# Optimization experiments

Hardware: AMD Instinct MI355X
Metric: run time of the kernel (lower is better)

## Reference

```python
import math
import jax
import jax.numpy as jnp
from jax import lax
import numpy as np

D_MODEL = 1024
BATCH = 8
SEQ = 2048
DEPTH = 2

GRID_W = 64
CTX_LEN = 256
N_BRANCH = 4
D_BRANCH = D_MODEL // N_BRANCH
S5_GROUP = 16
S5_GROUPS = D_BRANCH // S5_GROUP
S5_STATE = 64
HG_HEAD = 64
HG_HEADS = D_BRANCH // HG_HEAD
HG_CHUNK = 16
RET_HEAD = 64
RET_HEADS = D_BRANCH // RET_HEAD
RET_CHUNK = 64
ROPE_BASE = 10000.0
RW_HEAD = 64
RW_HEADS = D_BRANCH // RW_HEAD
RW_LORA = 16
RW_SHIFT_W = 3 * D_BRANCH + 4 * RW_LORA
LN_EPS = 1e-5
RMS_EPS = 1e-6
RW_GN_EPS = 64e-5
DEEPNORM_ALPHA = (2 * DEPTH) ** 0.25
DEEPNORM_BETA = (8 * DEPTH) ** -0.25
IN_WIDTHS = (D_BRANCH, D_BRANCH,
             D_BRANCH, 2 * D_BRANCH, D_BRANCH, D_BRANCH,
             D_BRANCH, D_BRANCH, D_BRANCH, D_BRANCH,
             RW_SHIFT_W, D_BRANCH,
             N_BRANCH * D_MODEL)
D_IN = sum(IN_WIDTHS)


def layer_norm(x):
    xf = x.astype(jnp.float32)
    mu = xf.mean(-1, keepdims=True)
    var = jnp.square(xf - mu).mean(-1, keepdims=True)
    return ((xf - mu) * lax.rsqrt(var + LN_EPS)).astype(x.dtype)


def rms_norm(x):
    xf = x.astype(jnp.float32)
    return xf * lax.rsqrt(jnp.square(xf).mean(-1, keepdims=True) + RMS_EPS)


def split_heads(a, head_dim):
    return a.reshape(*a.shape[:-1], a.shape[-1] // head_dim, head_dim)


def to_dirs(a):
    return jnp.stack([a, jnp.flip(a, axis=1)])


def flip_bwd(a):
    return jnp.stack([a[0], jnp.flip(a[1], axis=1)])


def from_dirs(a):
    return a[0] + jnp.flip(a[1], axis=1)


def _rope_half(x, pos):
    n = x.shape[-1] // 2
    freqs = ROPE_BASE ** (-jnp.arange(n, dtype=jnp.float32) / n)
    ang = pos.astype(jnp.float32)[:, None] * freqs
    cos = jnp.cos(ang)[:, None, :]
    sin = jnp.sin(ang)[:, None, :]
    x1, x2 = x[..., :n], x[..., n:]
    return jnp.concatenate([x1 * cos - x2 * sin, x1 * sin + x2 * cos], axis=-1)


def rotary_2d(x, rows, cols):
    half = x.shape[-1] // 2
    return jnp.concatenate([_rope_half(x[..., :half], rows), _rope_half(x[..., half:], cols)], axis=-1).astype(x.dtype)


def token_shift_centred(x, mu):
    x_prev = jnp.pad(x[:, :-1], ((0, 0), (1, 0), (0, 0)))
    x_next = jnp.pad(x[:, 1:], ((0, 0), (0, 1), (0, 0)))
    return x + mu[0] * (x_prev - x) + mu[1] * (x_next - x)


def _linear_combine(e1, e2):
    a1, b1 = e1
    a2, b2 = e2
    return a1 * a2, a2 * b1 + b2


def s5_mixer(u, lam_re, lam_im, log_dt, b_re, b_im, c_re, c_im, d_skip, h0):
    bsz, t_len, _ = u.shape
    f32 = jnp.float32
    lam = lax.complex(lam_re.astype(f32), lam_im.astype(f32))
    a_bar = jnp.exp(lam * jnp.exp(log_dt.astype(f32))[..., None])
    b_bar = ((a_bar - 1.0) / lam)[..., None] * lax.complex(b_re.astype(f32), b_im.astype(f32))
    ug = to_dirs(u.astype(f32).reshape(bsz, t_len, S5_GROUPS, S5_GROUP)).astype(jnp.complex64)
    bu = jnp.einsum('dgnp,dbtgp->dbtgn', b_bar, ug)
    bu = bu.at[:, :, 0].add(a_bar[:, None] * h0)
    a_seq = jnp.broadcast_to(a_bar[:, None, None], bu.shape)
    _, h = lax.associative_scan(_linear_combine, (a_seq, bu), axis=2)
    c_mat = lax.complex(c_re.astype(f32), c_im.astype(f32))
    y = jnp.einsum('gpn,btgn->btgp', c_mat, from_dirs(h)).real.reshape(bsz, t_len, D_BRANCH)
    return y + d_skip.astype(f32) * u.astype(f32), h[:, :, -1]


def chunk_state_scan(s0, decay, u):
    def step(s, inp):
        dec, uu = inp
        return dec * s + uu, s
    s_last, starts = lax.scan(step, s0, (jnp.moveaxis(decay, 2, 0), jnp.moveaxis(u, 2, 0)))
    return jnp.moveaxis(starts, 0, 2), s_last


def gla_chunkwise(q, k, v, log_f, s0, chunk):
    nd, bsz, t_len, n_h, _ = q.shape
    n = t_len // chunk
    rs = lambda a: a.reshape(nd, bsz, n, chunk, *a.shape[3:])
    q, k, v, log_f = rs(q), rs(k), rs(v), rs(log_f)
    b = jnp.cumsum(log_f, axis=3)
    causal = jnp.tril(jnp.ones((chunk, chunk), dtype=bool))
    diff = b[:, :, :, :, None] - b[:, :, :, None]
    decay = jnp.exp(jnp.where(causal[:, :, None, None], diff, -jnp.inf))
    attn = jnp.einsum('dbntshk,dbnthk,dbnshk->dbntsh', decay, q, k)
    o = jnp.einsum('dbntsh,dbnshv->dbnthv', attn, v)
    b_last = b[:, :, :, -1]
    u = jnp.einsum('dbnshk,dbnshv->dbnhkv', k * jnp.exp(b_last[:, :, :, None] - b), v)
    starts, s_last = chunk_state_scan(s0, jnp.exp(b_last)[..., None], u)
    o = o + jnp.einsum('dbnthk,dbnhkv->dbnthv', q * jnp.exp(b), starts)
    return o.reshape(nd, bsz, t_len, n_h, v.shape[-1]), s_last


def retention_chunkwise(q, k, v, log_gamma, s0):
    nd, bsz, t_len, n_h, _ = q.shape
    L = RET_CHUNK
    n = t_len // L
    rs = lambda a: a.reshape(nd, bsz, n, L, *a.shape[3:])
    q, k, v = rs(q), rs(k), rs(v)
    pos = jnp.arange(L, dtype=jnp.float32)
    rel = pos[:, None] - pos[None, :]
    dmat = jnp.exp(jnp.where((rel >= 0)[None, :, :, None], rel[None, :, :, None] * log_gamma[:, None, None, :], -jnp.inf))
    attn = jnp.einsum('dbnthk,dbnshk->dbntsh', q, k) * dmat[:, None, None]
    o = jnp.einsum('dbntsh,dbnshv->dbnthv', attn, v)
    q_dec = jnp.exp((pos + 1.0)[None, :, None] * log_gamma[:, None, :])
    k_dec = jnp.exp((L - 1.0 - pos)[None, :, None] * log_gamma[:, None, :])
    u = jnp.einsum('dbnshk,dsh,dbnshv->dbnhkv', k, k_dec, v)
    chunk_dec = jnp.broadcast_to(jnp.exp(L * log_gamma)[:, None, None, :, None, None], (nd, 1, n, n_h, 1, 1))
    starts, s_last = chunk_state_scan(s0, chunk_dec, u)
    o = o + jnp.einsum('dbnthk,dth,dbnhkv->dbnthv', q, q_dec, starts)
    return o.reshape(nd, bsz, t_len, n_h, v.shape[-1]), s_last


def _rwkv7_step(s, inp):
    r, w, k, v, kk, a = inp
    sa = jnp.einsum('dbhvk,dbhk->dbhv', s, -kk)
    s = s * w[..., None, :] + sa[..., None] * (kk * a)[..., None, :] + v[..., None] * k[..., None, :]
    return s, jnp.einsum('dbhvk,dbhk->dbhv', s, r)


def rwkv7_mixer(xs, w0, w2, a0, a2, k_k, k_a, r_k, gn_w, gn_b, s0):
    bsz, t_len, _ = xs.shape
    f32 = jnp.float32
    r, k, v, w_lo, a_lo = jnp.split(xs.astype(f32), [D_BRANCH, 2 * D_BRANCH, 3 * D_BRANCH, 3 * D_BRANCH + 2 * RW_LORA], axis=-1)
    w_lo = w_lo.reshape(bsz, t_len, 2, RW_LORA)
    a_lo = a_lo.reshape(bsz, t_len, 2, RW_LORA)
    lw = -jax.nn.softplus(-(w0[:, None, None] + jnp.einsum('btdr,drc->dbtc', jnp.tanh(w_lo), w2))) - 0.5
    decay = jnp.exp(-jnp.exp(lw))
    iclr = jax.nn.sigmoid(a0[:, None, None] + jnp.einsum('btdr,drc->dbtc', a_lo, a2))
    kk = split_heads(k * k_k, RW_HEAD)
    kk = kk / jnp.maximum(jnp.linalg.norm(kk, axis=-1, keepdims=True), 1e-12)
    k_dir = k[None] * (1.0 + (iclr - 1.0) * k_a)
    hs = lambda a: split_heads(a, RW_HEAD)
    seq = (to_dirs(hs(r)), flip_bwd(hs(decay)), flip_bwd(hs(k_dir)), to_dirs(hs(v)), to_dirs(kk), flip_bwd(hs(iclr)))
    s_last, o = lax.scan(_rwkv7_step, s0, tuple(jnp.moveaxis(a, 2, 0) for a in seq))
    o = from_dirs(jnp.moveaxis(o, 0, 2))
    mu = o.mean(-1, keepdims=True)
    var = jnp.square(o - mu).mean(-1, keepdims=True)
    o = ((o - mu) * lax.rsqrt(var + RW_GN_EPS)).reshape(bsz, t_len, D_BRANCH) * gn_w + gn_b
    bonus = (hs(r[None] * k_dir * r_k).sum(-1, keepdims=True) * hs(v)[None]).sum(0)
    return o + bonus.reshape(bsz, t_len, D_BRANCH), s_last


def zero_states(bsz):
    f32 = jnp.float32
    return (jnp.zeros((2, bsz, S5_GROUPS, S5_STATE), jnp.complex64),
            jnp.zeros((2, bsz, HG_HEADS, HG_HEAD, HG_HEAD), f32),
            jnp.zeros((2, bsz, RET_HEADS, RET_HEAD, RET_HEAD), f32),
            jnp.zeros((2, bsz, RW_HEADS, RW_HEAD, RW_HEAD), f32))


def mixer_layer(h, mod, states, grid, lp):
    f32 = jnp.float32
    bsz, t_len, _ = h.shape
    shift, scale, gate = jnp.split(mod, 3, axis=-1)
    u = layer_norm(h) * (1.0 + scale) + shift
    proj = u @ lp['w_in'] + lp['b_in']
    (s5_u, s5_z, hg_q, hg_f, hg_i, hg_z, rt_q, rt_k, rt_v, rt_z, rw_x, rw_z, gate_logits) = jnp.split(
        proj, np.cumsum(IN_WIDTHS)[:-1].tolist(), axis=-1)
    s5_h0, hg_s0, rt_s0, rw_s0 = states

    y, s5_h = s5_mixer(s5_u, lp['s5_lam_re'], lp['s5_lam_im'], lp['s5_log_dt'], lp['s5_b_re'], lp['s5_b_im'],
                       lp['s5_c_re'], lp['s5_c_im'], lp['s5_d'], s5_h0)
    y = jax.nn.gelu(y)
    y_a = y * jax.nn.sigmoid(y @ lp['s5_glu_w'] + lp['s5_glu_b']) * jax.nn.silu(s5_z)

    lb = lp['hg_lb'][:, None, None]
    fgate = lb + (1.0 - lb) * jax.nn.sigmoid(jnp.moveaxis(hg_f.astype(f32).reshape(bsz, t_len, 2, D_BRANCH), 2, 0))
    hh = lambda a: split_heads(a, HG_HEAD)
    o, hg_s = gla_chunkwise(to_dirs(hh(jax.nn.silu(hg_q))), flip_bwd(hh(1.0 - fgate)), to_dirs(hh(hg_i)),
                            flip_bwd(hh(jnp.log(fgate))), hg_s0, HG_CHUNK)
    y_b = rms_norm(from_dirs(o)).reshape(bsz, t_len, D_BRANCH) * lp['hg_norm_w'] * jax.nn.silu(hg_z)

    q = split_heads(rt_q, RET_HEAD)
    k = split_heads(rt_k, RET_HEAD) * RET_HEAD ** -0.5
    if grid is not None:
        q = rotary_2d(q, grid[0], grid[1])
        k = rotary_2d(k, grid[0], grid[1])
    log_gamma = -jnp.exp(lp['ret_decay'].astype(f32))
    o, rt_s = retention_chunkwise(to_dirs(q), to_dirs(k), to_dirs(split_heads(rt_v, RET_HEAD)), log_gamma, rt_s0)
    y_c = rms_norm(from_dirs(o)).reshape(bsz, t_len, D_BRANCH) * jax.nn.silu(rt_z)

    y_d, rw_s = rwkv7_mixer(token_shift_centred(rw_x, lp['rw_mu']), lp['rw_w0'], lp['rw_w2'], lp['rw_a0'],
                            lp['rw_a2'], lp['rw_kk'], lp['rw_ka'], lp['rw_rk'], lp['rw_gn_w'], lp['rw_gn_b'], rw_s0)
    y_d = y_d * jax.nn.silu(rw_z)

# ... rest of the reference not shown
```

## Files before the change

### kernel.hip

```cpp
#include <hip/hip_runtime.h>
#include <hip/hip_bf16.h>
#include <hip/hip_cooperative_groups.h>
#include <cstdio>
namespace cg = cooperative_groups;

typedef __attribute__((ext_vector_type(8))) short bf16x8;
typedef __attribute__((ext_vector_type(4))) float f32x4;
typedef unsigned short u16;

#define D_ 1024
#define NBATCH 8
#define TT 2304
#define MROWS 18432
#define PC 3904
#define DIN 8000
#define C_S5U 0
#define C_S5Z 256
#define C_HGQ 512
#define C_HGF 768
#define C_HGI 1280
#define C_HGZ 1536
#define C_RTQ 1792
#define C_RTK 2048
#define C_RTV 2304
// ... 368 lines not shown
    const int cl = wn * 32 + nt * 16 + (lane & 15);
#pragma unroll
    for (int mt = 0; mt < 4; mt++)
#pragma unroll
      for (int r = 0; r < 4; r++) lds[(wm * 64 + mt * 16 + (lane >> 4) * 4 + r) * 72 + cl] = f2bf(accm[mt][nt][r]);
  }
  __syncthreads();
  {
    const int t = tid_();
#pragma unroll
    for (int i = 0; i < 4; i++) {
      const int q = t + 256 * i, row = q >> 3, ch = q & 7;
      *(uint4*)(mg + (size_t)(m0 + row) * 1024 + n0 + ch * 8) = *(const uint4*)(lds + row * 72 + ch * 8);
    }
  }
}
__device__ void outproj_tile(const Params& p, int layer, int latonly, int tm, int tn, u16* lds) {
  int m0 = tile_m0(latonly, tm), n0 = tn * 128;
  f32x4 acc[4][4]; zero_acc(acc);
  gemm_kloop<4, 4>(acc, (const u16*)(p.ws + OFF_SCR) + (size_t)m0 * 1024, 1024,
                   (const u16*)(p.ws + OFF_WOT) + (size_t)n0 * 1024, 1024, 1024, lds);
  const int lane = tid_() & 63, w = tid_() >> 6, wm = w >> 1, wn = w & 1;
  const float* bias = p.in[33] + layer * 1024;
  const float* hi0 = hin_ptr(p, layer, m0);
  float* ho0 = hout_ptr(p, m0);
  const float* gate = (const float*)(p.ws + OFF_MODS) + ((size_t)layer * 9 + modrow_of(m0)) * 3072 + 2048;
  float* cs = (float*)lds;
#pragma unroll
  for (int nt = 0; nt < 4; nt++) {
    const int cl = wn * 64 + nt * 16 + (lane & 15);
    const float bv = bias[n0 + cl];
#pragma unroll
    for (int mt = 0; mt < 4; mt++)
#pragma unroll
      for (int r = 0; r < 4; r++) cs[(wm * 64 + mt * 16 + (lane >> 4) * 4 + r) * 132 + cl] = acc[mt][nt][r] + bv;
  }
  __syncthreads();
  {
    const int t = tid_();
#pragma unroll 4
    for (int i = 0; i < 16; i++) {
      const int q = t + 256 * i, row = q >> 5, ch = q & 31;
      const float4 a4 = *(const float4*)(cs + row * 132 + ch * 4);
      const float4 g4 = *(const float4*)(gate + n0 + ch * 4);
      const float4 h4 = *(const float4*)(hi0 + (size_t)row * 1024 + n0 + ch * 4);
      float4 o4;
      o4.x = 1.4142135623730951f * h4.x + g4.x * a4.x; o4.y = 1.4142135623730951f * h4.y + g4.y * a4.y;
      o4.z = 1.4142135623730951f * h4.z + g4.z * a4.z; o4.w = 1.4142135623730951f * h4.w + g4.w * a4.w;
      *(float4*)(ho0 + (size_t)row * 1024 + n0 + ch * 4) = o4;
    }
  }
}

__device__ void rwkv_scan_task(const Params& p, int layer, int task, float* lds) {
  const int t = tid_();
  const int rh = task & 1, h = (task >> 1) & 3, b = (task >> 3) & 7, d = task >> 6;
  float* sh_lora = lds;
  float* sh_w2 = sh_lora + 512;
  float* sh_a2 = sh_w2 + 1024;
  float* sh_r = sh_a2 + 1024;
  float* sh_w = sh_r + 1024;
  float* sh_k = sh_w + 1024;
  float* sh_kk = sh_k + 1024;
  float* sh_b = sh_kk + 1024;
  float* sh_v = sh_b + 1024;
  float* sh_o = sh_v + 512;
  const u16* proj = (const u16*)(p.ws + OFF_PROJ);
  u16* rwo = (u16*)(p.ws + OFF_RWO) + (size_t)d * MROWS * 256;
  float* bonus = (float*)(p.ws + OFF_BONUS) + (size_t)d * MROWS * 4;
  const float* mu0 = p.in[21] + (size_t)layer * 2 * 832;
  const float* mu1 = mu0 + 832;
  __syncthreads();
  for (int i = t; i < 1024; i += 256) {
    int rr = i >> 6, c = i & 63;
    sh_w2[i] = p.in[23][(((size_t)layer * 2 + d) * 16 + rr) * 256 + h * 64 + c];
    sh_a2[i] = p.in[25][(((size_t)layer * 2 + d) * 16 + rr) * 256 + h * 64 + c];
  }
  const int pst = t >> 4, cq = t & 15;
  const int ch0 = h * 64 + cq * 4;
  float mur0[4], mur1[4], muk0[4], muk1[4], w0v[4], a0v[4], kkw[4], kaw[4], rkw[4];
#pragma unroll
  for (int i = 0; i < 4; i++) {
    mur0[i] = mu0[ch0 + i]; mur1[i] = mu1[ch0 + i];
    muk0[i] = mu0[256 + ch0 + i]; muk1[i] = mu1[256 + ch0 + i];
    w0v[i] = p.in[22][((size_t)layer * 2 + d) * 256 + ch0 + i];
    a0v[i] = p.in[24][((size_t)layer * 2 + d) * 256 + ch0 + i];
    kkw[i] = p.in[26][layer * 256 + ch0 + i];
    kaw[i] = p.in[27][layer * 256 + ch0 + i];
    rkw[i] = p.in[28][layer * 256 + ch0 + i];
  }
  const int vch = 512 + h * 64 + rh * 32 + cq;
  const float muv0 = mu0[vch], muv1 = mu1[vch], muw0 = mu0[vch + 16], muw1 = mu1[vch + 16];
  const int lidx0 = t * 2;
  float lmu00, lmu01, lmu10, lmu11;
  {
    int q = lidx0 & 31;
    int col = q < 16 ? (768 + d * 16 + q) : (800 + d * 16 + (q - 16));
    lmu00 = mu0[col]; lmu01 = mu0[col + 1]; lmu10 = mu1[col]; lmu11 = mu1[col + 1];
  }
  const int rl = t >> 4, ks = t & 15;
  float4 S = make_float4(0.f, 0.f, 0.f, 0.f), S2 = make_float4(0.f, 0.f, 0.f, 0.f);
  unsigned lx0 = 0, lx1 = 0, lxp0 = 0, lxp1 = 0, lxn0 = 0, lxn1 = 0;
  uint2 rr_c, rr_p, rr_n, rk_c, rk_p, rk_n;
  unsigned rv_c, rv_p, rv_n, rw_c, rw_p, rw_n;
  auto fetch = [&](int s0) {
    {
      int st2 = lidx0 >> 5, q = lidx0 & 31;
      int j = jmap(d, s0 + st2);
      int col = q < 16 ? (768 + d * 16 + q) : (800 + d * 16 + (q - 16));
      const u16* pr = proj + ((size_t)(b * TT + j)) * PC + C_RWX + col;
      const u16* prp = has_prev(j) ? pr - PC : pr;
      const u16* prn = has_next(j) ? pr + PC : pr;
      lx0 = pr[0]; lx1 = pr[1]; lxp0 = prp[0]; lxp1 = prp[1]; lxn0 = prn[0]; lxn1 = prn[1];
    }
    int j = jmap(d, s0 + pst);
    const u16* pr = proj + ((size_t)(b * TT + j)) * PC + C_RWX;
    const u16* prp = has_prev(j) ? pr - PC : pr;
    const u16* prn = has_next(j) ? pr + PC : pr;
    rr_c = *(const uint2*)(pr + ch0); rr_p = *(const uint2*)(prp + ch0); rr_n = *(const uint2*)(prn + ch0);
    rk_c = *(const uint2*)(pr + 256 + ch0); rk_p = *(const uint2*)(prp + 256 + ch0); rk_n = *(const uint2*)(prn + 256 + ch0);
    rv_c = pr[vch]; rv_p = prp[vch]; rv_n = prn[vch];
    rw_c = pr[vch + 16]; rw_p = prp[vch + 16]; rw_n = prn[vch + 16];
  };
  auto unpack4 = [](uint2 v, float (&o)[4]) {
    o[0] = __uint_as_float(v.x << 16); o[1] = __uint_as_float(v.x & 0xffff0000u);
    o[2] = __uint_as_float(v.y << 16); o[3] = __uint_as_float(v.y & 0xffff0000u);
  };
  fetch(0);
  for (int s0 = 0; s0 < TT; s0 += 16) {
    {
      int st2 = lidx0 >> 5, q = lidx0 & 31;
      int ja = jmap(d, s0 + st2);
      const float hpa = has_prev(ja) ? 1.f : 0.f, hna = has_next(ja) ? 1.f : 0.f;
      float x0 = __uint_as_float(lx0 << 16), x1 = __uint_as_float(lx1 << 16);
      float xs0 = x0 + lmu00 * (__uint_as_float(lxp0 << 16) * hpa - x0) + lmu10 * (__uint_as_float(lxn0 << 16) * hna - x0);
      float xs1 = x1 + lmu01 * (__uint_as_float(lxp1 << 16) * hpa - x1) + lmu11 * (__uint_as_float(lxn1 << 16) * hna - x1);
      if (q < 16) {
        xs0 = 1.f - 2.f * __builtin_amdgcn_rcpf(__expf(2.f * xs0) + 1.f);
        xs1 = 1.f - 2.f * __builtin_amdgcn_rcpf(__expf(2.f * xs1) + 1.f);
      }
      *(float2*)(sh_lora + lidx0) = make_float2(xs0, xs1);
    }
    __syncthreads();
    const int jcur = jmap(d, s0 + pst);
    {
      const float hpf = has_prev(jcur) ? 1.f : 0.f, hnf = has_next(jcur) ? 1.f : 0.f;
      float r4[4], k4[4], t0[4], t1[4];
      unpack4(rr_c, r4); unpack4(rr_p, t0); unpack4(rr_n, t1);
#pragma unroll
      for (int i = 0; i < 4; i++) r4[i] = r4[i] + mur0[i] * (t0[i] * hpf - r4[i]) + mur1[i] * (t1[i] * hnf - r4[i]);
      unpack4(rk_c, k4); unpack4(rk_p, t0); unpack4(rk_n, t1);
#pragma unroll
      for (int i = 0; i < 4; i++) k4[i] = k4[i] + muk0[i] * (t0[i] * hpf - k4[i]) + muk1[i] * (t1[i] * hnf - k4[i]);
      float wl[4], al[4];
#pragma unroll
      for (int i = 0; i < 4; i++) { wl[i] = w0v[i]; al[i] = a0v[i]; }
      float lrow[32];
#pragma unroll
      for (int i4 = 0; i4 < 8; i4++) {
        float4 q4 = *(const float4*)(sh_lora + pst * 32 + i4 * 4);
        lrow[i4 * 4] = q4.x; lrow[i4 * 4 + 1] = q4.y; lrow[i4 * 4 + 2] = q4.z; lrow[i4 * 4 + 3] = q4.w;
      }
#pragma unroll
      for (int rr = 0; rr < 16; rr++) {
        float lw_ = lrow[rr], la_ = lrow[16 + rr];
        float4 w2 = *(const float4*)(sh_w2 + rr * 64 + cq * 4);
        float4 a2 = *(const float4*)(sh_a2 + rr * 64 + cq * 4);
        wl[0] += lw_ * w2.x; wl[1] += lw_ * w2.y; wl[2] += lw_ * w2.z; wl[3] += lw_ * w2.w;
        al[0] += la_ * a2.x; al[1] += la_ * a2.y; al[2] += la_ * a2.z; al[3] += la_ * a2.w;
      }
      float wv[4], kd[4], kk[4], bb[4];
      float ss = 0.f, bon = 0.f;
#pragma unroll
      for (int i = 0; i < 4; i++) {
        float a = wl[i];
        float lw = fminf(a, 0.f) - __logf(1.f + __expf(-fabsf(a))) - 0.5f;
        wv[i] = __expf(-__expf(lw));
        float ic = sigmoidf_(al[i]);
        float kr = k4[i] * kkw[i];
        kk[i] = kr; ss += kr * kr;
        kd[i] = k4[i] * (1.f + (ic - 1.f) * kaw[i]);
        bb[i] = ic;
        bon += r4[i] * kd[i] * rkw[i];
      }
      ss = allsum16(ss); bon = allsum16(bon);
      float inv = rsqrtf(fmaxf(ss, 1e-24f));
#pragma unroll
      for (int i = 0; i < 4; i++) { kk[i] *= inv; bb[i] *= kk[i]; }
      *(float4*)(sh_r + pst * 64 + cq * 4) = make_float4(r4[0], r4[1], r4[2], r4[3]);
      *(float4*)(sh_w + pst * 64 + cq * 4) = make_float4(wv[0], wv[1], wv[2], wv[3]);
      *(float4*)(sh_k + pst * 64 + cq * 4) = make_float4(kd[0], kd[1], kd[2], kd[3]);
      *(float4*)(sh_kk + pst * 64 + cq * 4) = make_float4(kk[0], kk[1], kk[2], kk[3]);
      *(float4*)(sh_b + pst * 64 + cq * 4) = make_float4(bb[0], bb[1], bb[2], bb[3]);
      if (rh == 0 && cq == 0) bonus[(size_t)(b * TT + jcur) * 4 + h] = bon;
      float xv = __uint_as_float(rv_c << 16);
      sh_v[pst * 32 + cq] = xv + muv0 * (__uint_as_float(rv_p << 16) * hpf - xv) + muv1 * (__uint_as_float(rv_n << 16) * hnf - xv);
      float xw = __uint_as_float(rw_c << 16);
      sh_v[pst * 32 + 16 + cq] = xw + muw0 * (__uint_as_float(rw_p << 16) * hpf - xw) + muw1 * (__uint_as_float(rw_n << 16) * hnf - xw);
    }
    __syncthreads();
    if (s0 + 16 < TT) fetch(s0 + 16);
    float oacc = 0.f, oacc2 = 0.f;
    {
      float4 nkk = *(const float4*)(sh_kk + ks * 4), nw = *(const float4*)(sh_w + ks * 4), nb4 = *(const float4*)(sh_b + ks * 4);
      float4 nk = *(const float4*)(sh_k + ks * 4), nr = *(const float4*)(sh_r + ks * 4);
      float nv = sh_v[rl], nv2 = sh_v[16 + rl];
#pragma unroll 2
      for (int st = 0; st < 16; st++) {
        const float4 kk4 = nkk, w4 = nw, b4 = nb4, k4 = nk, r4 = nr; const float vv = nv, vv2 = nv2;
        {
          const int sn = (st + 1) & 15;
          nkk = *(const float4*)(sh_kk + sn * 64 + ks * 4); nw = *(const float4*)(sh_w + sn * 64 + ks * 4);
          nb4 = *(const float4*)(sh_b + sn * 64 + ks * 4); nk = *(const float4*)(sh_k + sn * 64 + ks * 4);
          nr = *(const float4*)(sh_r + sn * 64 + ks * 4); nv = sh_v[sn * 32 + rl]; nv2 = sh_v[sn * 32 + 16 + rl];
        }
        float sa = -((S.x * kk4.x + S.y * kk4.y) + (S.z * kk4.z + S.w * kk4.w));
        float sa2 = -((S2.x * kk4.x + S2.y * kk4.y) + (S2.z * kk4.z + S2.w * kk4.w));
        sa = allsum16(sa); sa2 = allsum16(sa2);
        S.x = S.x * w4.x + (sa * b4.x + vv * k4.x);
        S.y = S.y * w4.y + (sa * b4.y + vv * k4.y);
        S.z = S.z * w4.z + (sa * b4.z + vv * k4.z);
        S.w = S.w * w4.w + (sa * b4.w + vv * k4.w);
        S2.x = S2.x * w4.x + (sa2 * b4.x + vv2 * k4.x);
        S2.y = S2.y * w4.y + (sa2 * b4.y + vv2 * k4.y);
        S2.z = S2.z * w4.z + (sa2 * b4.z + vv2 * k4.z);
        S2.w = S2.w * w4.w + (sa2 * b4.w + vv2 * k4.w);
        float o = (S.x * r4.x + S.y * r4.y) + (S.z * r4.z + S.w * r4.w);
        float o2 = (S2.x * r4.x + S2.y * r4.y) + (S2.z * r4.z + S2.w * r4.w);
        o = allsum16(o); o2 = allsum16(o2);
        oacc = (ks == st) ? o : oacc;
        oacc2 = (ks == st) ? o2 : oacc2;
      }
    }
    sh_o[ks * 32 + rl] = oacc;
    sh_o[ks * 32 + 16 + rl] = oacc2;
    __syncthreads();
    {
      u16* op = rwo + (size_t)(b * TT + jcur) * 256 + h * 64 + rh * 32 + cq;
      op[0] = f2bf(sh_o[pst * 32 + cq]);
      op[16] = f2bf(sh_o[pst * 32 + 16 + cq]);
    }
  }
}

__device__ void rwkv_combine_row(const Params& p, int layer, int row) {
  const int lane = tid_() & 63, h = tid_() >> 6;
  const int ch = h * 64 + lane;
  int b = row / TT, j = row - b * TT;
  const u16* rwo = (const u16*)(p.ws + OFF_RWO);
  float o = bf2f(rwo[(size_t)row * 256 + ch]) + bf2f(rwo[(size_t)MROWS * 256 + (size_t)row * 256 + ch]);
  float mean = wavesum(o) * (1.f / 64.f);
  float dlt = o - mean;
  float var = wavesum(dlt * dlt) * (1.f / 64.f);
  float on = dlt * rsqrtf(var + 64e-5f) * p.in[29][layer * 256 + ch] + p.in[30][layer * 256 + ch];
  u16* proj = (u16*)(p.ws + OFF_PROJ);
  u16* pr = proj + (size_t)row * PC;
  const float* mu0 = p.in[21] + (size_t)layer * 2 * 832; const float* mu1 = mu0 + 832;
  int vc = C_RWX + 512 + ch;
  float xv = bf2f(pr[vc]);
  float xvp = has_prev(j) ? bf2f(pr[vc - PC]) : 0.f;
  float xvn = has_next(j) ? bf2f(pr[vc + PC]) : 0.f;
  float v = xv + mu0[512 + ch] * (xvp - xv) + mu1[512 + ch] * (xvn - xv);
  const float* bonus = (const float*)(p.ws + OFF_BONUS);
  float bs = bonus[(size_t)row * 4 + h] + bonus[(size_t)MROWS * 4 + (size_t)row * 4 + h];
  float z = bf2f(pr[C_RWZ + ch]);
  pr[C_RWZ + ch] = f2bf((on + bs * v) * siluf_(z));
}

template <int MX, int PASS>
__device__ __forceinline__ void gla_sweep(const Params& p, int layer, int d, int b, int h, int c, float* lds) {
  const int t = tid_(), w = t >> 6, lane = t & 63;
  float* kbuf = lds;
  float* fbuf = kbuf + 1024;
  float* qbuf = fbuf + 1024;
  float* vbuf = qbuf + 1024;
  float* part = vbuf + 1024;
  u16* proj = (u16*)(p.ws + OFF_PROJ);
  const int dbh = (d * 8 + b) * 4 + h;
  float* stt = (float*)(p.ws + (MX == 0 ? OFF_HGST : OFF_RTST)) + ((size_t)dbh * 9 + c) * 4096;
  float S[16];
#pragma unroll
  for (int i = 0; i < 16; i++) S[i] = PASS == 1 ? 0.f : stt[(w * 16 + i) * 64 + lane];
  float gam = 1.f;
  if (MX == 1) gam = __expf(-__expf(p.in[20][((size_t)layer * 2 + d) * 4 + h]));
  float Pl = 1.f;
  const int pst = t >> 4, c4 = (t & 15) * 4;
  float lb4[4] = {0.f, 0.f, 0.f, 0.f};
  if (MX == 0 && layer == 1) {
#pragma unroll
    for (int i = 0; i < 4; i++) {
      float l0 = p.in[18][(0 * 2 + d) * 256 + h * 64 + c4 + i], l1 = p.in[18][(1 * 2 + d) * 256 + h * 64 + c4 + i];
      float mx = fmaxf(l0, l1);
      float e0 = __expf(l0 - mx), e1 = __expf(l1 - mx);
// ... 73 lines not shown
    if (PASS == 2 && d == 1) {
#pragma unroll
      for (int e = 0; e < 4; e++) {
        size_t row = (size_t)(b * TT + jmap(d, s0 + w * 4 + e));
        pf_o[e] = ofp[row * ofs]; pf_z[e] = proj[row * PC + zcol];
      }
    }
#pragma unroll 2
    for (int st = 0; st < 16; st++) {
      const float vv = vbuf[st * 64 + lane];
      float o = 0.f;
#pragma unroll
      for (int i4 = 0; i4 < 4; i4++) {
        float4 kv = *(const float4*)(kbuf + st * 64 + w * 16 + i4 * 4);
        float4 fv = make_float4(gam, gam, gam, gam);
        if (MX == 0) fv = *(const float4*)(fbuf + st * 64 + w * 16 + i4 * 4);
        S[i4*4]   = fv.x * S[i4*4]   + kv.x * vv;
        S[i4*4+1] = fv.y * S[i4*4+1] + kv.y * vv;
        S[i4*4+2] = fv.z * S[i4*4+2] + kv.z * vv;
        S[i4*4+3] = fv.w * S[i4*4+3] + kv.w * vv;
        if (PASS == 2) {
          float4 qv = *(const float4*)(qbuf + st * 64 + w * 16 + i4 * 4);
          o += S[i4*4] * qv.x + S[i4*4+1] * qv.y + S[i4*4+2] * qv.z + S[i4*4+3] * qv.w;
        }
      }
      if (MX == 0 && PASS == 1) { if (lane < 16) Pl *= fbuf[st * 64 + w * 16 + lane]; }
      if (PASS == 2) part[(w * 16 + st) * 64 + lane] = o;
    }
    if (PASS == 2) {
      __syncthreads();
#pragma unroll
      for (int e = 0; e < 4; e++) {
        int st = w * 4 + e;
        float o = part[(0 * 16 + st) * 64 + lane] + part[(1 * 16 + st) * 64 + lane] + part[(2 * 16 + st) * 64 + lane] + part[(3 * 16 + st) * 64 + lane];
        int j = jmap(d, s0 + st);
        size_t row = (size_t)(b * TT + j);
        if (d == 0) {
          ofp[row * ofs] = f2bf(o);
        } else {
          o += bf2f(pf_o[e]);
          float ss = wavesum(o * o);
          float y = o * rsqrtf(ss * (1.f / 64.f) + 1e-6f) * normw;
          proj[row * PC + ycol] = f2bf(y * siluf_(bf2f(pf_z[e])));
        }
      }
    }
  }
  if (PASS == 1) {
#pragma unroll
    for (int i = 0; i < 16; i++) stt[(w * 16 + i) * 64 + lane] = S[i];
    if (MX == 0 && lane < 16) ((float*)(p.ws + OFF_HGP))[((size_t)dbh * 9 + c) * 64 + w * 16 + lane] = Pl;
  }
}
__device__ void gla_p1_task(const Params& p, int layer, int task, float* lds) {
  int c = task % 9; int q = task / 9; int h = q & 3; q >>= 2; int b = q & 7; q >>= 3; int d = q & 1; int mx = q >> 1;
  if (mx == 0) gla_sweep<0, 1>(p, layer, d, b, h, c, lds);
  else gla_sweep<1, 1>(p, layer, d, b, h, c, lds);
}
__device__ void gla_p2_task(const Params& p, int layer, int mx, int b, int h, int nc, float* lds) {
  int cb = nc == 0 ? 0 : 9 - nc;
  if (mx == 0) { gla_sweep<0, 2>(p, layer, 0, b, h, nc, lds); __threadfence_block(); gla_sweep<0, 2>(p, layer, 1, b, h, cb, lds); }
  else { gla_sweep<1, 2>(p, layer, 0, b, h, nc, lds); __threadfence_block(); gla_sweep<1, 2>(p, layer, 1, b, h, cb, lds); }
}
__device__ void gla_carry_task(const Params& p, int layer, int task) {
  int e = task * 256 + tid_();
  int v = e & 63, k = (e >> 6) & 63, dbh = (e >> 12) & 63, mx = e >> 18;
  float* stt = (float*)(p.ws + (mx == 0 ? OFF_HGST : OFF_RTST)) + (size_t)dbh * 9 * 4096 + k * 64 + v;
  const float* P = (const float*)(p.ws + OFF_HGP) + (size_t)dbh * 9 * 64 + k;
  float pg = 1.f;
  if (mx == 1) { int d = dbh >> 5, h = dbh & 3; pg = __expf(-256.f * __expf(p.in[20][((size_t)layer * 2 + d) * 4 + h])); }
  float S = 0.f;
  for (int c = 0; c < 9; c++) {
    float E = stt[(size_t)c * 4096];
    stt[(size_t)c * 4096] = S;
    float pp = mx == 0 ? P[c * 64] : pg;
    S = pp * S + E;
  }
}

__device__ __forceinline__ int s5_bwd_chunk(int nc) { return nc < 4 ? 3 - nc : 39 - nc; }
template <int PASS>
__device__ void s5_task(const Params& p, int layer, int task, float* lds) {
  const int t = tid_(), w = t >> 6, lane = t & 63;
  int gq = task & 3; int q = task >> 2; int nc = q % 36; int b = q / 36;
  const int g = gq * 4 + w;
  float* ubuf = lds + w * 256;
  u16* hbuf = (u16*)(lds + 1024) + w * (16 * 136);
  float* ybuf = lds + 1024 + 4352 + w * 1024;
  u16* proj = (u16*)(p.ws + OFF_PROJ);
  float2* st5 = (float2*)(p.ws + OFF_S5ST);
  bf16x8 cfrag[4];
  if (PASS == 2) {
    const float* cre = p.in[13] + ((size_t)layer * 16 + g) * 16 * 64;
    const float* cim = p.in[14] + ((size_t)layer * 16 + g) * 16 * 64;
    int pp = lane & 15;
#pragma unroll
    for (int ks = 0; ks < 4; ks++)
#pragma unroll
      for (int i = 0; i < 8; i++) {
        int kidx = ks * 32 + (lane >> 4) * 8 + i; int n = kidx >> 1;
        float val = (kidx & 1) ? -cim[pp * 64 + n] : cre[pp * 64 + n];
        cfrag[ks][i] = (short)f2bf(val);
      }
  }
  for (int d = 0; d < 2; d++) {
    float lre = p.in[8][(((size_t)layer * 2 + d) * 16 + g) * 64 + lane];
    float lim = p.in[9][(((size_t)layer * 2 + d) * 16 + g) * 64 + lane];
    float dt = __expf(p.in[10][((size_t)layer * 2 + d) * 16 + g]);
    float mag = __expf(lre * dt);
    float sn, cs; sincosf(lim * dt, &sn, &cs);
    float are = mag * cs, aim = mag * sn;
    float den = 1.f / (lre * lre + lim * lim);
    float cre_ = ((are - 1.f) * lre + aim * lim) * den;
    float cim_ = (aim * lre - (are - 1.f) * lim) * den;
    float bbr[16], bbi[16];
// ... 53 lines not shown
          int st = (lane >> 4) * 4 + r;
          int jl = d == 0 ? sub * 16 + st : 63 - (sub * 16 + st);
          float* yp = ybuf + jl * 16 + (lane & 15);
          if (d == 0) *yp = acc[r]; else *yp += acc[r];
        }
      }
    }
    if (PASS == 1) st5[sidx] = make_float2(hre, him);
  }
  if (PASS == 2) {
    __syncthreads();
    const float* dsk = p.in[15] + layer * 256 + g * 16;
#pragma unroll
    for (int i = 0; i < 16; i++) {
      int idx = lane + 64 * i; int jl = idx >> 4, pp = idx & 15;
      u16* up = proj + (size_t)(b * TT + nc * 64 + jl) * PC + C_S5U + g * 16 + pp;
      float y = ybuf[jl * 16 + pp] + dsk[pp] * bf2f(*up);
      *up = f2bf(geluf_(y));
    }
  }
}
__device__ void s5_carry_task(const Params& p, int layer, int task) {
  int e = task * 256 + tid_();
  int n = e & 63, g = (e >> 6) & 15, d = e >> 13;
  float lre = p.in[8][(((size_t)layer * 2 + d) * 16 + g) * 64 + n];
  float lim = p.in[9][(((size_t)layer * 2 + d) * 16 + g) * 64 + n];
  float dt = __expf(p.in[10][((size_t)layer * 2 + d) * 16 + g]);
  float mag = __expf(lre * dt * 64.f);
  float sn, cs; sincosf(lim * dt * 64.f, &sn, &cs);
  float are = mag * cs, aim = mag * sn;
  float2* st5 = (float2*)(p.ws + OFF_S5ST) + (size_t)(e >> 6) * 36 * 64 + n;
  float sre = 0.f, sim = 0.f;
  for (int c = 0; c < 36; c++) {
    float2 E = st5[(size_t)c * 64];
    st5[(size_t)c * 64] = make_float2(sre, sim);
    float nre = are * sre - aim * sim + E.x;
    float nim = are * sim + aim * sre + E.y;
    sre = nre; sim = nim;
  }
}

__device__ __forceinline__ void group_barrier(unsigned* cnt, unsigned target) {
  __syncthreads();
  if (tid_() == 0) {
    __threadfence();
    __hip_atomic_fetch_add(cnt, 1u, __ATOMIC_RELAXED, __HIP_MEMORY_SCOPE_AGENT);
    while (__hip_atomic_load(cnt, __ATOMIC_RELAXED, __HIP_MEMORY_SCOPE_AGENT) < target) __builtin_amdgcn_s_sleep(2);
    __threadfence();
  }
  __syncthreads();
}
#define LDS_FLOATS 18432
#define SYNC() grid.sync()

__global__ void __launch_bounds__(256, 2) fwd_megakernel(Params p) {
  cg::grid_group grid = cg::this_grid();
  __shared__ __attribute__((aligned(16))) float lds[LDS_FLOATS];
  const int bid = blockIdx.x, nb = gridDim.x, t = tid_();

  for (int task = bid; task < N_CONVERT_TASKS + 96 + 1; task += nb) {
    if (task < 96) mods_task(p, task, lds);
    else if (task == 96) {
      if (t < 4) ((unsigned*)(p.ws + OFF_BAR))[t] = 0u;
      float* rope = (float*)(p.ws + OFF_ROPE);
      for (int i = t; i < 1024; i += 256) {
        int pos = i >> 4, fi = i & 15;
        float fr = powf(10000.f, -(float)fi / 16.f);
        float ang = (float)pos * fr;
        rope[i * 2] = cosf(ang); rope[i * 2 + 1] = sinf(ang);
      }
    } else convert_task(p, 0, task - 97, lds);
  }
  SYNC();
  for (int task = bid; task < MROWS / 4; task += nb) ln_row(p, 0, 0, task * 4 + (t >> 6));
  SYNC();

  for (int layer = 0; layer < 2; layer++) {
    const int latonly = layer;
    if ((nb & 7) == 0) { int tm, tn; for (int it = 0; xcd_tile(it, bid, nb, 144, 31, 6, tm, tn); it++) inproj_tile(p, layer, tm, tn, (u16*)lds); }
    else for (int task = bid; task < 144 * 31; task += nb) inproj_tile(p, layer, task / 31, task % 31, (u16*)lds);
    SYNC();
    {
      const int ncg = latonly ? 8 : 9, ncs = latonly ? 32 : 36;
      const int NG = 64 * ncg, NS = 32 * ncs;
      auto p2_task = [&](int task) {
        if (task < NG) {
          int nc = task % ncg + (latonly ? 1 : 0); int q = task / ncg; int h = q & 3; q >>= 2; int b = q & 7; int mx = q >> 3;
          gla_p2_task(p, layer, mx, b, h, nc, lds);
        } else {
          int q = task - NG; int gq = q & 3; q >>= 2; int nc = q % ncs + (latonly ? 4 : 0); int b = q / ncs;
          s5_task<2>(p, layer, ((b * 36 + nc) << 2) | gq, lds);
        }
      };
      if (nb >= 256) {
        unsigned* bar = (unsigned*)(p.ws + OFF_BAR);
        const int ng = nb - 128;
        if (bid < 128) {
          rwkv_scan_task(p, layer, bid, lds);
          if (t == 0) {
            while (__hip_atomic_load(bar, __ATOMIC_RELAXED, __HIP_MEMORY_SCOPE_AGENT) < (unsigned)ng * (2u * layer + 2u)) __builtin_amdgcn_s_sleep(8);
            __threadfence();
          }
          __syncthreads();
        } else {
          const int gb = bid - 128;
          for (int task = gb; task < 2304; task += ng) {
            if (task < 1152) gla_p1_task(p, layer, task, lds); else s5_task<1>(p, layer, task - 1152, lds);
          }
          group_barrier(bar, (unsigned)ng * (2u * layer + 1u));
          for (int task = gb; task < 2048 + 64; task += ng) {
            if (task < 2048) gla_carry_task(p, layer, task); else s5_carry_task(p, layer, task - 2048);
          }
          group_barrier(bar, (unsigned)ng * (2u * layer + 2u));
        }
        int* shq = (int*)(lds + LDS_FLOATS - 4);
        for (;;) {
          __syncthreads();
          if (t == 0) *shq = (int)__hip_atomic_fetch_add(bar + 1 + layer, 1u, __ATOMIC_RELAXED, __HIP_MEMORY_SCOPE_AGENT);
          __syncthreads();
          const int task = *shq;
          if (task >= NG + NS) break;
          p2_task(task);
        }
        SYNC();
      } else {
        for (int task = bid; task < 128 + 2304; task += nb) {
          if (task < 128) rwkv_scan_task(p, layer, task, lds);
          else if (task < 128 + 1152) gla_p1_task(p, layer, task - 128, lds);
          else s5_task<1>(p, layer, task - 128 - 1152, lds);
        }
        SYNC();
        for (int task = bid; task < 2048 + 64; task += nb) {
          if (task < 2048) gla_carry_task(p, layer, task); else s5_carry_task(p, layer, task - 2048);
        }
        SYNC();
        for (int task = bid; task < NG + NS; task += nb) p2_task(task);
        SYNC();
      }
    }
    {
      const int ntm = latonly ? 128 : 144;
      for (int task = bid; task < ntm * 2 + MROWS; task += nb) {
        if (task < ntm * 2) glu_tile(p, layer, latonly, task >> 1, task & 1, (u16*)lds);
        else {
          int row = task - ntm * 2;
          if (!(latonly && (row % TT) < 256)) rwkv_combine_row(p, layer, row);
        }
      }
    }
    SYNC();
    {
      const int ntm = latonly ? 128 : 144;
      if ((nb & 7) == 0) { int tm, tn; for (int it = 0; xcd_tile(it, bid, nb, ntm, 16, 8, tm, tn); it++) merge_tile(p, layer, latonly, tm, tn, (u16*)lds); }
      else for (int task = bid; task < ntm * 16; task += nb) merge_tile(p, layer, latonly, task >> 4, task & 15, (u16*)lds);
    }
    SYNC();
    {
      const int ntm = latonly ? 128 : 144;
      if ((nb & 7) == 0) { int tm, tn; for (int it = 0; xcd_tile(it, bid, nb, ntm, 8, 8, tm, tn); it++) outproj_tile(p, layer, latonly, tm, tn, (u16*)lds); }
      else for (int task = bid; task < ntm * 8; task += nb) outproj_tile(p, layer, latonly, task >> 3, task & 7, (u16*)lds);
    }
    SYNC();
    if (layer == 0) {
      for (int task = bid; task < MROWS / 4 + N_CONVERT_TASKS; task += nb) {
        if (task < N_CONVERT_TASKS) convert_task(p, 1, task, lds);
        else ln_row(p, 1, 0, (task - N_CONVERT_TASKS) * 4 + (t >> 6));
      }
      SYNC();
    } else {
      for (int task = bid; task < NBATCH * 2048 / 4; task += nb) {
        int r = task * 4 + (t >> 6); int b = r >> 11, tl = r & 2047;
        ln_row(p, 1, 1, b * TT + 256 + tl);
      }
    }
  }
}

extern "C" void kernel_launch(void* const* d_in, const int* in_sizes, int n_in,
                              void* d_out, int out_size, void* d_ws, size_t ws_size,
                              hipStream_t stream) {
  static int grid_blocks = 0;
  if (!grid_blocks) {
// ... 18 lines not shown
```

Baseline: 4.204 ms.

## Split RWKV scan over more blocks and add MFMA-based retention sweep

Templates the RWKV-7 scan so each block handles 16 value rows instead of 32. This doubles the number of scan blocks (256 instead of 128) and shortens the sequential per-block critical path, at the cost of fewer blocks left for the GLA/S5 work running alongside. It also replaces the retention branch's generic gla_sweep with a dedicated ret_sweep that uses bf16 MFMA for the chunk state and intra-chunk attention, applying rotary and decay in the loads.

```diff
diff --git a/kernel.hip b/kernel.hip
--- a/kernel.hip
+++ b/kernel.hip
@@ -444,9 +444,12 @@
   }
 }
 
+template <bool TWO>
 __device__ void rwkv_scan_task(const Params& p, int layer, int task, float* lds) {
   const int t = tid_();
-  const int rh = task & 1, h = (task >> 1) & 3, b = (task >> 3) & 7, d = task >> 6;
+  const int rh = TWO ? (task & 1) : (task & 3), h = TWO ? ((task >> 1) & 3) : ((task >> 2) & 3);
+  const int b = TWO ? ((task >> 3) & 7) : ((task >> 4) & 7), d = TWO ? (task >> 6) : (task >> 7);
+  constexpr int RPB = TWO ? 32 : 16;
   float* sh_lora = lds;
   float* sh_w2 = sh_lora + 512;
   float* sh_a2 = sh_w2 + 1024;
@@ -481,8 +484,8 @@
     kaw[i] = p.in[27][layer * 256 + ch0 + i];
     rkw[i] = p.in[28][layer * 256 + ch0 + i];
   }
-  const int vch = 512 + h * 64 + rh * 32 + cq;
-  const float muv0 = mu0[vch], muv1 = mu1[vch], muw0 = mu0[vch + 16], muw1 = mu1[vch + 16];
+  const int vch = 512 + h * 64 + rh * RPB + cq;
+  const float muv0 = mu0[vch], muv1 = mu1[vch], muw0 = TWO ? mu0[vch + 16] : 0.f, muw1 = TWO ? mu1[vch + 16] : 0.f;
   const int lidx0 = t * 2;
   float lmu00, lmu01, lmu10, lmu11;
   {
@@ -494,7 +497,7 @@
   float4 S = make_float4(0.f, 0.f, 0.f, 0.f), S2 = make_float4(0.f, 0.f, 0.f, 0.f);
   unsigned lx0 = 0, lx1 = 0, lxp0 = 0, lxp1 = 0, lxn0 = 0, lxn1 = 0;
   uint2 rr_c, rr_p, rr_n, rk_c, rk_p, rk_n;
-  unsigned rv_c, rv_p, rv_n, rw_c, rw_p, rw_n;
+  unsigned rv_c, rv_p, rv_n, rw_c = 0, rw_p = 0, rw_n = 0;
   auto fetch = [&](int s0) {
     {
       int st2 = lidx0 >> 5, q = lidx0 & 31;
@@ -512,7 +515,7 @@
     rr_c = *(const uint2*)(pr + ch0); rr_p = *(const uint2*)(prp + ch0); rr_n = *(const uint2*)(prn + ch0);
     rk_c = *(const uint2*)(pr + 256 + ch0); rk_p = *(const uint2*)(prp + 256 + ch0); rk_n = *(const uint2*)(prn + 256 + ch0);
     rv_c = pr[vch]; rv_p = prp[vch]; rv_n = prn[vch];
-    rw_c = pr[vch + 16]; rw_p = prp[vch + 16]; rw_n = prn[vch + 16];
+    if (TWO) { rw_c = pr[vch + 16]; rw_p = prp[vch + 16]; rw_n = prn[vch + 16]; }
   };
   auto unpack4 = [](uint2 v, float (&o)[4]) {
     o[0] = __uint_as_float(v.x << 16); o[1] = __uint_as_float(v.x & 0xffff0000u);
@@ -588,7 +591,7 @@
       float xv = __uint_as_float(rv_c << 16);
       sh_v[pst * 32 + cq] = xv + muv0 * (__uint_as_float(rv_p << 16) * hpf - xv) + muv1 * (__uint_as_float(rv_n << 16) * hnf - xv);
       float xw = __uint_as_float(rw_c << 16);
-      sh_v[pst * 32 + 16 + cq] = xw + muw0 * (__uint_as_float(rw_p << 16) * hpf - xw) + muw1 * (__uint_as_float(rw_n << 16) * hnf - xw);
+      if (TWO) sh_v[pst * 32 + 16 + cq] = xw + muw0 * (__uint_as_float(rw_p << 16) * hpf - xw) + muw1 * (__uint_as_float(rw_n << 16) * hnf - xw);
     }
     __syncthreads();
     if (s0 + 16 < TT) fetch(s0 + 16);
@@ -607,30 +610,34 @@
           nr = *(const float4*)(sh_r + sn * 64 + ks * 4); nv = sh_v[sn * 32 + rl]; nv2 = sh_v[sn * 32 + 16 + rl];
         }
         float sa = -((S.x * kk4.x + S.y * kk4.y) + (S.z * kk4.z + S.w * kk4.w));
-        float sa2 = -((S2.x * kk4.x + S2.y * kk4.y) + (S2.z * kk4.z + S2.w * kk4.w));
-        sa = allsum16(sa); sa2 = allsum16(sa2);
+        float sa2 = 0.f;
+        if (TWO) sa2 = -((S2.x * kk4.x + S2.y * kk4.y) + (S2.z * kk4.z + S2.w * kk4.w));
+        sa = allsum16(sa); if (TWO) sa2 = allsum16(sa2);
         S.x = S.x * w4.x + (sa * b4.x + vv * k4.x);
         S.y = S.y * w4.y + (sa * b4.y + vv * k4.y);
         S.z = S.z * w4.z + (sa * b4.z + vv * k4.z);
         S.w = S.w * w4.w + (sa * b4.w + vv * k4.w);
-        S2.x = S2.x * w4.x + (sa2 * b4.x + vv2 * k4.x);
-        S2.y = S2.y * w4.y + (sa2 * b4.y + vv2 * k4.y);
-        S2.z = S2.z * w4.z + (sa2 * b4.z + vv2 * k4.z);
-        S2.w = S2.w * w4.w + (sa2 * b4.w + vv2 * k4.w);
+        if (TWO) {
+          S2.x = S2.x * w4.x + (sa2 * b4.x + vv2 * k4.x);
+          S2.y = S2.y * w4.y + (sa2 * b4.y + vv2 * k4.y);
+          S2.z = S2.z * w4.z + (sa2 * b4.z + vv2 * k4.z);
+          S2.w = S2.w * w4.w + (sa2 * b4.w + vv2 * k4.w);
+        }
         float o = (S.x * r4.x + S.y * r4.y) + (S.z * r4.z + S.w * r4.w);
-        float o2 = (S2.x * r4.x + S2.y * r4.y) + (S2.z * r4.z + S2.w * r4.w);
-        o = allsum16(o); o2 = allsum16(o2);
+        float o2 = 0.f;
+        if (TWO) o2 = (S2.x * r4.x + S2.y * r4.y) + (S2.z * r4.z + S2.w * r4.w);
+        o = allsum16(o); if (TWO) o2 = allsum16(o2);
         oacc = (ks == st) ? o : oacc;
         oacc2 = (ks == st) ? o2 : oacc2;
       }
     }
     sh_o[ks * 32 + rl] = oacc;
-    sh_o[ks * 32 + 16 + rl] = oacc2;
+    if (TWO) sh_o[ks * 32 + 16 + rl] = oacc2;
     __syncthreads();
     {
-      u16* op = rwo + (size_t)(b * TT + jcur) * 256 + h * 64 + rh * 32 + cq;
+      u16* op = rwo + (size_t)(b * TT + jcur) * 256 + h * 64 + rh * RPB + cq;
       op[0] = f2bf(sh_o[pst * 32 + cq]);
-      op[16] = f2bf(sh_o[pst * 32 + 16 + cq]);
+      if (TWO) op[16] = f2bf(sh_o[pst * 32 + 16 + cq]);
     }
   }
 }
@@ -810,15 +817,204 @@
     if (MX == 0 && lane < 16) ((float*)(p.ws + OFF_HGP))[((size_t)dbh * 9 + c) * 64 + w * 16 + lane] = Pl;
   }
 }
+
+#define RS 72
+template <int PASS>
+__device__ __forceinline__ void ret_sweep(const Params& p, int layer, int d, int b, int h, int nc, int cstep, u16* lds) {
+  const int t = tid_(), lane = t & 63, w4 = t >> 6;
+  u16* Qs = lds;
+  u16* Ks = Qs + 64 * RS;
+  u16* Kt = Ks + 64 * RS;
+  u16* Vt = Kt + 64 * RS;
+  u16* Vd = Vt + 64 * RS;
+  u16* Ps = Vd + 64 * RS;
+  u16* St = Ps + 64 * RS;
+  u16* proj = (u16*)(p.ws + OFF_PROJ);
+  const float* rope = (const float*)(p.ws + OFF_ROPE);
+  const float lg = -__expf(p.in[20][((size_t)layer * 2 + d) * 4 + h]) * 1.4426950408889634f;
+  const float g64 = exp2f(64.f * lg);
+  const int dbh = (d * 8 + b) * 4 + h;
+  float* stt = (float*)(p.ws + OFF_RTST) + ((size_t)dbh * 9 + cstep) * 4096;
+  f32x4 accS[4];
+#pragma unroll
+  for (int nt = 0; nt < 4; nt++)
+#pragma unroll
+    for (int r = 0; r < 4; r++)
+      accS[nt][r] = PASS == 1 ? 0.f : stt[(w4 * 16 + (lane >> 4) * 4 + r) * 64 + nt * 16 + (lane & 15)];
+  uint4 rq[2], rqp[2], rk[2], rkp[2], rv[2];
+  auto fetch = [&](int w) {
+#pragma unroll
+    for (int e = 0; e < 2; e++) {
+      const int q = t + 256 * e, sl = q & 63, c8 = (q >> 6) * 8;
+      const u16* pr = proj + (size_t)(b * TT + nc * 256 + w * 64 + sl) * PC + h * 64;
+      rk[e] = *(const uint4*)(pr + C_RTK + c8); rkp[e] = *(const uint4*)(pr + C_RTK + (c8 ^ 16));
+      rv[e] = *(const uint4*)(pr + C_RTV + c8);
+      if (PASS == 2) { rq[e] = *(const uint4*)(pr + C_RTQ + c8); rqp[e] = *(const uint4*)(pr + C_RTQ + (c8 ^ 16)); }
+    }
+  };
+  auto up = [](uint4 v, float (&o)[8]) {
+    const unsigned* u = (const unsigned*)&v;
+#pragma unroll
+    for (int i = 0; i < 4; i++) { o[2 * i] = __uint_as_float(u[i] << 16); o[2 * i + 1] = __uint_as_float(u[i] & 0xffff0000u); }
+  };
+  fetch(d == 0 ? 0 : 3);
+  for (int wi = 0; wi < 4; wi++) {
+    const int w = d == 0 ? wi : 3 - wi;
+    __syncthreads();
+    if (PASS == 2 && wi == 0) {
+#pragma unroll
+      for (int nt = 0; nt < 4; nt++)
+        *(uint2*)(St + (nt * 16 + (lane & 15)) * RS + w4 * 16 + (lane >> 4) * 4) =
+            make_uint2(pack2(accS[nt][0], accS[nt][1]), pack2(accS[nt][2], accS[nt][3]));
+    }
+#pragma unroll
+    for (int e = 0; e < 2; e++) {
+      const int q = t + 256 * e, sl = q & 63, c8 = (q >> 6) * 8;
+      const int j = nc * 256 + w * 64 + sl;
+      float kx[8], kp[8], vx[8], qx[8], qp[8];
+      up(rk[e], kx); up(rkp[e], kp); up(rv[e], vx);
+      if (PASS == 2) { up(rq[e], qx); up(rqp[e], qp); }
+      if (j >= 256) {
+        const int tl = j - 256;
+        const int pos = (c8 & 32) ? (tl & 63) : (tl >> 6);
+        const float* rp = rope + (pos * 16 + (c8 & 15)) * 2;
+        const float sgn = (c8 & 16) ? 1.f : -1.f;
+#pragma unroll
+        for (int i2 = 0; i2 < 4; i2++) {
+          const float4 cs = *(const float4*)(rp + i2 * 4);
+          kx[2 * i2] = kx[2 * i2] * cs.x + sgn * kp[2 * i2] * cs.y;
+          kx[2 * i2 + 1] = kx[2 * i2 + 1] * cs.z + sgn * kp[2 * i2 + 1] * cs.w;
+          if (PASS == 2) {
+            qx[2 * i2] = qx[2 * i2] * cs.x + sgn * qp[2 * i2] * cs.y;
+            qx[2 * i2 + 1] = qx[2 * i2 + 1] * cs.z + sgn * qp[2 * i2 + 1] * cs.w;
+          }
+        }
+      }
+      const float dec = exp2f((float)(d == 0 ? 63 - sl : sl) * lg);
+      u16 kb[8];
+#pragma unroll
+      for (int i = 0; i < 8; i++) {
+        kb[i] = f2bf(kx[i] * 0.125f);
+        Kt[(c8 + i) * RS + sl] = kb[i];
+        Vd[(c8 + i) * RS + sl] = f2bf(vx[i] * dec);
+      }
+      if (PASS == 2) {
+        uint4 kk4, qq4;
+        kk4.x = kb[0] | ((unsigned)kb[1] << 16); kk4.y = kb[2] | ((unsigned)kb[3] << 16);
+        kk4.z = kb[4] | ((unsigned)kb[5] << 16); kk4.w = kb[6] | ((unsigned)kb[7] << 16);
+        qq4.x = pack2(qx[0], qx[1]); qq4.y = pack2(qx[2], qx[3]); qq4.z = pack2(qx[4], qx[5]); qq4.w = pack2(qx[6], qx[7]);
+        *(uint4*)(Ks + sl * RS + c8) = kk4;
+        *(uint4*)(Qs + sl * RS + c8) = qq4;
+        const unsigned short* vraw = (const unsigned short*)&rv[e];
+#pragma unroll
+        for (int i = 0; i < 8; i++) Vt[(c8 + i) * RS + sl] = vraw[i];
+      }
+    }
+    __syncthreads();
+    if (wi + 1 < 4) fetch(d == 0 ? wi + 1 : 2 - wi);
+    if (PASS == 2) {
+      f32x4 accP[4];
+#pragma unroll
+      for (int nt = 0; nt < 4; nt++) accP[nt] = (f32x4){0.f, 0.f, 0.f, 0.f};
+      bf16x8 aq[2];
+#pragma unroll
+      for (int kk = 0; kk < 2; kk++) aq[kk] = *(const bf16x8*)(Qs + (w4 * 16 + (lane & 15)) * RS + kk * 32 + (lane >> 4) * 8);
+#pragma unroll
+      for (int kk = 0; kk < 2; kk++)
+#pragma unroll
+        for (int nt = 0; nt < 4; nt++) {
+          bf16x8 bk = *(const bf16x8*)(Ks + (nt * 16 + (lane & 15)) * RS + kk * 32 + (lane >> 4) * 8);
+          accP[nt] = __builtin_amdgcn_mfma_f32_16x16x32_bf16(aq[kk], bk, accP[nt], 0, 0, 0);
+        }
+#pragma unroll
+      for (int nt = 0; nt < 4; nt++)
+#pragma unroll
+        for (int r = 0; r < 4; r++) {
+          const int il = w4 * 16 + (lane >> 4) * 4 + r, sl = nt * 16 + (lane & 15);
+          const int e = d == 0 ? il - sl : sl - il;
+          const float f = e >= 0 ? exp2f((float)e * lg) : 0.f;
+          Ps[il * RS + sl] = f2bf(accP[nt][r] * f);
+        }
+      __syncthreads();
+      f32x4 accO[4], accI[4];
+#pragma unroll
+      for (int nt = 0; nt < 4; nt++) { accO[nt] = (f32x4){0.f, 0.f, 0.f, 0.f}; accI[nt] = (f32x4){0.f, 0.f, 0.f, 0.f}; }
+#pragma unroll
+      for (int kk = 0; kk < 2; kk++) {
+        bf16x8 ap = *(const bf16x8*)(Ps + (w4 * 16 + (lane & 15)) * RS + kk * 32 + (lane >> 4) * 8);
+#pragma unroll
+        for (int nt = 0; nt < 4; nt++) {
+          bf16x8 bv = *(const bf16x8*)(Vt + (nt * 16 + (lane & 15)) * RS + kk * 32 + (lane >> 4) * 8);
+          accO[nt] = __builtin_amdgcn_mfma_f32_16x16x32_bf16(ap, bv, accO[nt], 0, 0, 0);
+          bf16x8 bs = *(const bf16x8*)(St + (nt * 16 + (lane & 15)) * RS + kk * 32 + (lane >> 4) * 8);
+          accI[nt] = __builtin_amdgcn_mfma_f32_16x16x32_bf16(aq[kk], bs, accI[nt], 0, 0, 0);
+        }
+      }
+      u16* ofp = (u16*)(p.ws + OFF_RETOF);
+#pragma unroll
+      for (int r = 0; r < 4; r++) {
+        const int il = w4 * 16 + (lane >> 4) * 4 + r;
+        const size_t row = (size_t)(b * TT + nc * 256 + w * 64 + il);
+        const float rho = exp2f((float)(d == 0 ? il + 1 : 64 - il) * lg);
+        float o[4], ss = 0.f;
+#pragma unroll
+        for (int nt = 0; nt < 4; nt++) {
+          o[nt] = accO[nt][r] + rho * accI[nt][r];
+          if (d == 1) o[nt] += bf2f(ofp[row * 256 + h * 64 + nt * 16 + (lane & 15)]);
+          ss += o[nt] * o[nt];
+        }
+        if (d == 0) {
+#pragma unroll
+          for (int nt = 0; nt < 4; nt++) ofp[row * 256 + h * 64 + nt * 16 + (lane & 15)] = f2bf(o[nt]);
+        } else {
+          ss = allsum16(ss);
+          const float sc = rsqrtf(ss * (1.f / 64.f) + 1e-6f);
+#pragma unroll
+          for (int nt = 0; nt < 4; nt++) {
+            const int cv = h * 64 + nt * 16 + (lane & 15);
+            const float z = bf2f(proj[row * PC + C_RTZ + cv]);
+            proj[row * PC + C_RTQ + cv] = f2bf(o[nt] * sc * siluf_(z));
+          }
+        }
+      }
+    }
+#pragma unroll
+    for (int nt = 0; nt < 4; nt++)
+#pragma unroll
+      for (int r = 0; r < 4; r++) accS[nt][r] *= g64;
+#pragma unroll
+    for (int kk = 0; kk < 2; kk++) {
+      bf16x8 ak = *(const bf16x8*)(Kt + (w4 * 16 + (lane & 15)) * RS + kk * 32 + (lane >> 4) * 8);
+#pragma unroll
+      for (int nt = 0; nt < 4; nt++) {
+        bf16x8 bv = *(const bf16x8*)(Vd + (nt * 16 + (lane & 15)) * RS + kk * 32 + (lane >> 4) * 8);
+        accS[nt] = __builtin_amdgcn_mfma_f32_16x16x32_bf16(ak, bv, accS[nt], 0, 0, 0);
+      }
+    }
+    if (PASS == 2 && wi + 1 < 4) {
+      __syncthreads();
+#pragma unroll
+      for (int nt = 0; nt < 4; nt++)
+        *(uint2*)(St + (nt * 16 + (lane & 15)) * RS + w4 * 16 + (lane >> 4) * 4) =
+            make_uint2(pack2(accS[nt][0], accS[nt][1]), pack2(accS[nt][2], accS[nt][3]));
+    }
+  }
+  if (PASS == 1) {
+#pragma unroll
+    for (int nt = 0; nt < 4; nt++)
+#pragma unroll
+      for (int r = 0; r < 4; r++) stt[(w4 * 16 + (lane >> 4) * 4 + r) * 64 + nt * 16 + (lane & 15)] = accS[nt][r];
+  }
+}
 __device__ void gla_p1_task(const Params& p, int layer, int task, float* lds) {
   int c = task % 9; int q = task / 9; int h = q & 3; q >>= 2; int b = q & 7; q >>= 3; int d = q & 1; int mx = q >> 1;
   if (mx == 0) gla_sweep<0, 1>(p, layer, d, b, h, c, lds);
-  else gla_sweep<1, 1>(p, layer, d, b, h, c, lds);
+  else { const int nc = d == 0 ? c : (c == 0 ? 0 : 9 - c); ret_sweep<1>(p, layer, d, b, h, nc, c, (u16*)lds); }
 }
 __device__ void gla_p2_task(const Params& p, int layer, int mx, int b, int h, int nc, float* lds) {
   int cb = nc == 0 ? 0 : 9 - nc;
   if (mx == 0) { gla_sweep<0, 2>(p, layer, 0, b, h, nc, lds); __threadfence_block(); gla_sweep<0, 2>(p, layer, 1, b, h, cb, lds); }
-  else { gla_sweep<1, 2>(p, layer, 0, b, h, nc, lds); __threadfence_block(); gla_sweep<1, 2>(p, layer, 1, b, h, cb, lds); }
+  else { ret_sweep<2>(p, layer, 0, b, h, nc, nc, (u16*)lds); __threadfence_block(); ret_sweep<2>(p, layer, 1, b, h, nc, cb, (u16*)lds); }
 }
 __device__ void gla_carry_task(const Params& p, int layer, int task) {
   int e = task * 256 + tid_();
@@ -978,6 +1174,8 @@
 }
 #define LDS_FLOATS 18432
 #define SYNC() grid.sync()
+#define RW_TWO false
+#define NRW (RW_TWO ? 128 : 256)
 
 __global__ void __launch_bounds__(256, 2) fwd_megakernel(Params p) {
   cg::grid_group grid = cg::this_grid();
@@ -1018,18 +1216,18 @@
           s5_task<2>(p, layer, ((b * 36 + nc) << 2) | gq, lds);
         }
       };
-      if (nb >= 256) {
+      if (nb >= NRW + 128) {
         unsigned* bar = (unsigned*)(p.ws + OFF_BAR);
-        const int ng = nb - 128;
-        if (bid < 128) {
-          rwkv_scan_task(p, layer, bid, lds);
+        const int ng = nb - NRW;
+        if (bid < NRW) {
+          rwkv_scan_task<RW_TWO>(p, layer, bid, lds);
           if (t == 0) {
             while (__hip_atomic_load(bar, __ATOMIC_RELAXED, __HIP_MEMORY_SCOPE_AGENT) < (unsigned)ng * (2u * layer + 2u)) __builtin_amdgcn_s_sleep(8);
             __threadfence();
           }
           __syncthreads();
         } else {
-          const int gb = bid - 128;
+          const int gb = bid - NRW;
           for (int task = gb; task < 2304; task += ng) {
             if (task < 1152) gla_p1_task(p, layer, task, lds); else s5_task<1>(p, layer, task - 1152, lds);
           }
@@ -1050,10 +1248,10 @@
         }
         SYNC();
       } else {
-        for (int task = bid; task < 128 + 2304; task += nb) {
-          if (task < 128) rwkv_scan_task(p, layer, task, lds);
-          else if (task < 128 + 1152) gla_p1_task(p, layer, task - 128, lds);
-          else s5_task<1>(p, layer, task - 128 - 1152, lds);
+        for (int task = bid; task < NRW + 2304; task += nb) {
+          if (task < NRW) rwkv_scan_task<RW_TWO>(p, layer, task, lds);
+          else if (task < NRW + 1152) gla_p1_task(p, layer, task - NRW, lds);
+          else s5_task<1>(p, layer, task - NRW - 1152, lds);
         }
         SYNC();
         for (int task = bid; task < 2048 + 64; task += nb) {
```

New measurement: 4.075 ms. -3.1%, faster.
